# Optimization experiments

Hardware: AMD Instinct MI355X
Metric: run time of the kernel (lower is better)

Reference implementation:

```python
"""Hybrid decoder layer: macaron half-step SwiGLU FFNs around a Hymba-style parallel-head-group token mixer.

The mixer splits its width between two head groups that read the same normalised input:
  A) LongNet-style dilated sliding-window softmax attention (NoPE, causal), mixing the
     dilation configs (128,1), (512,4), (2048,16) weighted by their softmax denominators;
  B) gated DeltaNet (Qwen3-Next style): short causal conv on q/k/v, L2-normalised q/k,
     per-head decay and beta, chunked delta rule, gated RMSNorm on the output.
Inputs: x (BATCH, SEQ, D_MODEL) float32 plus parameters. Output: (BATCH, SEQ, D_MODEL).
"""
import math
import jax, jax.numpy as jnp
from jax import lax
import numpy as np

D_MODEL = 4096
BATCH = 4
SEQ = 2048
DEPTH = 1

D_FF = 11008
ATTN_HEAD_DIM = 128
N_ATTN_HEADS = D_MODEL // (2 * ATTN_HEAD_DIM)
D_ATTN = N_ATTN_HEADS * ATTN_HEAD_DIM
DILATED_CONFIGS = ((128, 1), (512, 4), (2048, 16))
ATTN_BLOCK = 128
DN_HEAD_DIM = 128
N_DN_HEADS = D_MODEL // (2 * DN_HEAD_DIM)
D_DN = N_DN_HEADS * DN_HEAD_DIM
CONV_WIDTH = 4
CHUNK = 64
D_MIX = D_ATTN + D_DN
IN_SPLITS = (D_ATTN, D_ATTN, D_ATTN, 3 * D_DN, D_DN, N_DN_HEADS, N_DN_HEADS)
D_IN_PROJ = sum(IN_SPLITS)
EPS = 1e-6


def _rmsnorm(x, w):
    xf = x.astype(jnp.float32)
    y = xf * lax.rsqrt(jnp.mean(xf * xf, axis=-1, keepdims=True) + EPS)
    return (y * w.astype(jnp.float32)).astype(x.dtype)


def _swiglu(h, w_gate, w_up, w_down):
    return (jax.nn.silu(h @ w_gate) * (h @ w_up)) @ w_down


def _band_attention(q, k, v, steps):
    """Causal sliding window over a (residue-class) sequence: query l sees keys l-steps..l.
    q,k,v: (G, L, H, Dh). Returns running max m (G,L,H), unnormalised numerator (G,L,H,Dh),
    denominator (G,L,H), all float32 and relative to m."""
    G, L, H, Dh = q.shape
    nb = -(-L // ATTN_BLOCK)
    lp = nb * ATTN_BLOCK
    qb = jnp.pad(q, ((0, 0), (0, lp - L), (0, 0), (0, 0))).reshape(G, nb, ATTN_BLOCK, H, Dh)

    def band(t):
        t = jnp.pad(t, ((0, 0), (ATTN_BLOCK, lp - L), (0, 0), (0, 0)))
        t = t.reshape(G, nb + 1, ATTN_BLOCK, H, Dh)
        return jnp.concatenate([t[:, :-1], t[:, 1:]], axis=2)

    kw, vw = band(k), band(v)
    s = jnp.einsum('gnqhd,gnkhd->gnhqk', qb, kw, preferred_element_type=jnp.float32) * (Dh ** -0.5)
    i = jnp.arange(ATTN_BLOCK)[:, None]
    j = jnp.arange(2 * ATTN_BLOCK)[None, :]
    dist = i + ATTN_BLOCK - j
    kpos = jnp.arange(nb)[:, None, None] * ATTN_BLOCK - ATTN_BLOCK + j
    valid = (dist >= 0) & (dist <= steps) & (kpos >= 0)
    s = jnp.where(valid[:, None], s, -jnp.inf)
    m = jnp.max(s, axis=-1, keepdims=True)
    p = jnp.exp(s - m)
    den = jnp.sum(p, axis=-1)
    num = jnp.einsum('gnhqk,gnkhd->gnqhd', p, vw.astype(jnp.float32))
    m = m[..., 0].transpose(0, 1, 3, 2).reshape(G, lp, H)[:, :L]
    den = den.transpose(0, 1, 3, 2).reshape(G, lp, H)[:, :L]
    num = num.reshape(G, lp, H, Dh)[:, :L]
    return m, num, den


def _dilated_attention(q, k, v):
    """q,k,v: (B,S,H,Dh). Query t attends t, t-d, ..., t-window for each (window,d);
    keys gathered by stride via residue classes t = l*d + r; configs merged by denominators."""
    B, S, H, Dh = q.shape
    ms, nums, dens = [], [], []
    for window, d in DILATED_CONFIGS:
        L = S // d

        def to_res(t):
            return t.reshape(B, L, d, H, Dh).transpose(0, 2, 1, 3, 4).reshape(B * d, L, H, Dh)

        def from_res(t):
            rest = t.shape[2:]
            return jnp.swapaxes(t.reshape(B, d, L, *rest), 1, 2).reshape(B, S, *rest)

        m, num, den = _band_attention(to_res(q), to_res(k), to_res(v), window // d)
        ms.append(from_res(m)); nums.append(from_res(num)); dens.append(from_res(den))
    m_all = jnp.stack(ms)
    w = jnp.exp(m_all - jnp.max(m_all, axis=0, keepdims=True))
    num = jnp.sum(w[..., None] * jnp.stack(nums), axis=0)
    den = jnp.sum(w * jnp.stack(dens), axis=0)
    return num / den[..., None]


def _causal_conv(x, w):
    """Depthwise causal conv. x: (B,S,C), w: (CONV_WIDTH, C)."""
    S = x.shape[1]
    xp = jnp.pad(x, ((0, 0), (CONV_WIDTH - 1, 0), (0, 0)))
    return sum(w[i] * xp[:, i:i + S] for i in range(CONV_WIDTH))


def _gated_delta_rule(q, k, v, g, beta):
    """Chunked gated delta rule. q,k: (B,S,H,Dk), v: (B,S,H,Dv), g (log decay), beta: (B,S,H).
    S_t = a_t (I - b_t k_t k_t^T) S_{t-1} + b_t k_t v_t^T,  o_t = S_t^T q_t."""
    B, S, H, Dk = q.shape
    Dv = v.shape[-1]
    N = S // CHUNK

    def chunks(t):
        return jnp.swapaxes(t.reshape(B, N, CHUNK, H, *t.shape[3:]), 2, 3)

    q, k, v, g, beta = (chunks(t.astype(jnp.float32)) for t in (q, k, v, g, beta))
    gc = jnp.cumsum(g, axis=-1)
    idx = jnp.arange(CHUNK)
    incl = idx[:, None] >= idx[None, :]
    strict = idx[:, None] > idx[None, :]
    decay = jnp.exp(jnp.where(incl, gc[..., :, None] - gc[..., None, :], -jnp.inf))
    kb = k * beta[..., None]
    kk = jnp.einsum('bnhid,bnhjd->bnhij', kb, k)
    a = jnp.where(strict, kk * decay, 0.0) + jnp.eye(CHUNK, dtype=jnp.float32)
    rhs = jnp.concatenate([kb * jnp.exp(gc)[..., None], v * beta[..., None]], axis=-1)
    sol = lax.linalg.triangular_solve(a, rhs, left_side=True, lower=True, unit_diagonal=True)
    w_c, u_c = sol[..., :Dk], sol[..., Dk:]
    qk = jnp.einsum('bnhid,bnhjd->bnhij', q, k) * decay
    q_dec = q * jnp.exp(gc)[..., None]
    k_dec = k * jnp.exp(gc[..., -1:] - gc)[..., None]
    g_last = jnp.exp(gc[..., -1])

    def step(state, xs):
        wc, uc, qkc, qdc, kdc, glc = xs
        v_new = uc - jnp.einsum('bhcd,bhdv->bhcv', wc, state)
        o = jnp.einsum('bhcd,bhdv->bhcv', qdc, state) + jnp.einsum('bhij,bhjv->bhiv', qkc, v_new)
        state = state * glc[..., None, None] + jnp.einsum('bhcd,bhcv->bhdv', kdc, v_new)
        return state, o

    xs = tuple(jnp.moveaxis(t, 1, 0) for t in (w_c, u_c, qk, q_dec, k_dec, g_last))
    state0 = jnp.zeros((B, H, Dk, Dv), jnp.float32)
    _, o = lax.scan(step, state0, xs)
    return o.transpose(1, 0, 3, 2, 4).reshape(B, S, H, Dv)


def _hybrid_mixer(h, w_in, conv_w, a_log, dt_bias, dn_norm, w_out):
    B, S, _ = h.shape
    proj = h @ w_in
    cuts = [int(c) for c in np.cumsum(IN_SPLITS)[:-1]]
    aq, ak, av, dqkv, dz, db, da = jnp.split(proj, cuts, axis=-1)
    heads_a = lambda t: t.reshape(B, S, N_ATTN_HEADS, ATTN_HEAD_DIM)
    attn = _dilated_attention(heads_a(aq), heads_a(ak), heads_a(av))
    attn = attn.reshape(B, S, D_ATTN).astype(h.dtype)
    dqkv = jax.nn.silu(_causal_conv(dqkv, conv_w))
    dq, dk, dv = jnp.split(dqkv, 3, axis=-1)
    heads_b = lambda t: t.reshape(B, S, N_DN_HEADS, DN_HEAD_DIM).astype(jnp.float32)
    dq, dk, dv = heads_b(dq), heads_b(dk), heads_b(dv)
    l2 = lambda t: t * lax.rsqrt(jnp.sum(t * t, axis=-1, keepdims=True) + EPS)
    dq = l2(dq) * (DN_HEAD_DIM ** -0.5)
    dk = l2(dk)
    beta = jax.nn.sigmoid(db.astype(jnp.float32))
    g = -jnp.exp(a_log.astype(jnp.float32)) * jax.nn.softplus(da.astype(jnp.float32) + dt_bias.astype(jnp.float32))
    o = _gated_delta_rule(dq, dk, dv, g, beta)
    o = o * lax.rsqrt(jnp.mean(o * o, axis=-1, keepdims=True) + EPS) * dn_norm.astype(jnp.float32)
    o = o * jax.nn.silu(heads_b(dz))
    dn = o.reshape(B, S, D_DN).astype(h.dtype)
    return jnp.concatenate([attn, dn], axis=-1) @ w_out


def setup_inputs(seed: int = 0) -> dict:
    key = jax.random.key(seed)
    ks = jax.random.split(key, 20)
    f32 = jnp.float32
    nrm = lambda k, shape, fan_in: jax.random.normal(k, shape, f32) * fan_in ** -0.5
    gain = lambda k, n: 1.0 + 0.05 * jax.random.normal(k, (n,), f32)
    dt = jnp.exp(jax.random.uniform(ks[9], (N_DN_HEADS,), f32, math.log(1e-3), math.log(1e-1)))
    return {
        "x": jax.random.normal(ks[0], (BATCH, SEQ, D_MODEL), f32),
        "ffn1_norm": gain(ks[1], D_MODEL),
        "ffn1_w_gate": nrm(ks[2], (D_MODEL, D_FF), D_MODEL),
        "ffn1_w_up": nrm(ks[3], (D_MODEL, D_FF), D_MODEL),
        "ffn1_w_down": nrm(ks[4], (D_FF, D_MODEL), D_FF),
        "mix_norm": gain(ks[5], D_MODEL),
        "w_in": nrm(ks[6], (D_MODEL, D_IN_PROJ), D_MODEL),
        "conv_w": nrm(ks[7], (CONV_WIDTH, 3 * D_DN), CONV_WIDTH),
        "a_log": jnp.log(jax.random.uniform(ks[8], (N_DN_HEADS,), f32, 1.0, 16.0)),
        "dt_bias": dt + jnp.log(-jnp.expm1(-dt)),
        "dn_norm": gain(ks[10], DN_HEAD_DIM),
        "w_out": nrm(ks[11], (D_MIX, D_MODEL), D_MIX),
        "ffn2_norm": gain(ks[12], D_MODEL),
        "ffn2_w_gate": nrm(ks[13], (D_MODEL, D_FF), D_MODEL),
        "ffn2_w_up": nrm(ks[14], (D_MODEL, D_FF), D_MODEL),
        "ffn2_w_down": nrm(ks[15], (D_FF, D_MODEL), D_FF),
        "final_norm": gain(ks[16], D_MODEL),
    }


def reference(x, ffn1_norm, ffn1_w_gate, ffn1_w_up, ffn1_w_down, mix_norm, w_in, conv_w,
              a_log, dt_bias, dn_norm, w_out, ffn2_norm, ffn2_w_gate, ffn2_w_up, ffn2_w_down,
              final_norm):
    h = x
    for _ in range(DEPTH):
        h = h + 0.5 * _swiglu(_rmsnorm(h, ffn1_norm), ffn1_w_gate, ffn1_w_up, ffn1_w_down)
        h = h + _hybrid_mixer(_rmsnorm(h, mix_norm), w_in, conv_w, a_log, dt_bias, dn_norm, w_out)
        h = h + 0.5 * _swiglu(_rmsnorm(h, ffn2_norm), ffn2_w_gate, ffn2_w_up, ffn2_w_down)
    return _rmsnorm(h, final_norm)
```

## Files before the change

kernel.hip:

```cpp
#include <hip/hip_runtime.h>
#include <cstdio>
#include <cstdint>

#ifndef ONE_LAUNCH
#define ONE_LAUNCH 1
#endif
#ifndef PROBE_X
#define PROBE_X 0
#endif
#ifndef PROBE_RESETQ
#define PROBE_RESETQ 0
#endif
#ifndef DEFER_AT
#define DEFER_AT 5
#endif
#ifndef PROBE_BARS
#define PROBE_BARS 0
#endif
#ifndef QORDER
#define QORDER 1
#endif
#ifndef PROBE_REP
#define PROBE_REP -1
#endif
// ... 435 lines not shown
        const bf16x8 A0 = __builtin_shufflevector(a0, a1, 0, 1, 2, 3, 4, 5, 6, 7), A1 = __builtin_shufflevector(a2, a3, 0, 1, 2, 3, 4, 5, 6, 7);
        oacc[dt] = __builtin_amdgcn_mfma_f32_32x32x16_bf16(A0, pf0, oacc[dt], 0, 0, 0);
        oacc[dt] = __builtin_amdgcn_mfma_f32_32x32x16_bf16(A1, pf1, oacc[dt], 0, 0, 0);
    }
}
__device__ __forceinline__ void attn_wg(const bf16* PROJ, bf16* CONCAT, int wu, LAS unsigned char* L, int tid, int lane, int wave) {
    const int half = wu & 1, bh = (wu >> 1) & 63, blk = 3 - (wu >> 7), h = bh & 15, b = bh >> 4;
    const int rho = 4 * (wave & 3) + 2 * half + (wave >> 2);
    const int i = lane & 31, hh = lane >> 5, l0 = blk * 32;
    const int tq = 16 * (l0 + i) + rho;
    const size_t rowbase = (size_t)b * SEQ;
    bf16x8 qf[8];
    { const bf16* qp = PROJ + (rowbase + tq) * LDP + PJ_Q + h * HD + 8 * hh;
#pragma unroll
      for (int s = 0; s < 8; ++s) qf[s] = *(const bf16x8*)(qp + 16 * s); }
    f32x16 oacc[4];
#pragma unroll
    for (int dt = 0; dt < 4; ++dt)
#pragma unroll
        for (int r = 0; r < 16; ++r) oacc[dt][r] = 0.f;
    float mrun = -1e30f, lrun = 0.f;
    const int g16 = lane >> 4, i16 = lane & 15;
    const int troff = (4 * (g16 >> 1) + (i16 >> 2)) * 320 + (16 * (g16 & 1) + 4 * (i16 & 3)) * 2;
    const bf16* kbase = PROJ + rowbase * LDP + PJ_K + h * HD;
    const bf16* vbase = PROJ + rowbase * LDP + PJ_V + h * HD;
    constexpr int TILE = ATT_VS_BYTES;
    __syncthreads();
    { const int kA = 512 * blk - 128 > 0 ? 512 * blk - 128 : 0, nt = (512 * blk + 511 - kA) / 32 + 1;
      const int row = tid >> 4, ch = tid & 15, lq = tq;
      u32x4 kr, vr;
      { int tok = kA + row; tok = tok < SEQ - 1 ? tok : SEQ - 1; kr = *(const u32x4*)(kbase + (size_t)tok * LDP + 8 * ch); vr = *(const u32x4*)(vbase + (size_t)tok * LDP + 8 * ch); }
      *(LAS u32x4*)(L + row * 272 + 16 * ch) = kr; *(LAS u32x4*)(L + ATT_KS_BYTES + row * 320 + 16 * ch) = vr;
      __syncthreads();
      for (int j = 0; j < nt; ++j) {
          const bool more = j + 1 < nt;
          if (more) { int tok = kA + 32 * (j + 1) + row; tok = tok < SEQ - 1 ? tok : SEQ - 1; kr = *(const u32x4*)(kbase + (size_t)tok * LDP + 8 * ch); vr = *(const u32x4*)(vbase + (size_t)tok * LDP + 8 * ch); }
          const LAS unsigned char* tb = L + (j & 1) * TILE;
          att_tile(tb, tb + ATT_KS_BYTES, kA + 32 * j, lq, i, hh, troff, qf, oacc, mrun, lrun);
          if (more) { LAS unsigned char* nb = L + ((j + 1) & 1) * TILE; *(LAS u32x4*)(nb + row * 272 + 16 * ch) = kr; *(LAS u32x4*)(nb + ATT_KS_BYTES + row * 320 + 16 * ch) = vr; }
          __syncthreads();
      } }
    { const int kB = 4 * l0 - 128 > 0 ? 4 * l0 - 128 : 0, nt = (4 * l0 + 127 - kB) / 32 + 1;
      const int grp = wave >> 2, tg = tid & 255, row = tg >> 3, ch = 2 * (tg & 7), rd = rho & 3, lq = 4 * (l0 + i) + (rho >> 2);
      LAS unsigned char* gb = L + grp * 2 * TILE;
      u32x4 kr0, kr1, vr0, vr1;
      { int tok = ((kB + row) << 2) + rd; tok = tok < SEQ - 1 ? tok : SEQ - 1; const bf16* kp = kbase + (size_t)tok * LDP + 8 * ch; const bf16* vp = vbase + (size_t)tok * LDP + 8 * ch;
        kr0 = *(const u32x4*)kp; kr1 = *(const u32x4*)(kp + 8); vr0 = *(const u32x4*)vp; vr1 = *(const u32x4*)(vp + 8); }
      { LAS u32x4* kd = (LAS u32x4*)(gb + row * 272 + 16 * ch); kd[0] = kr0; kd[1] = kr1; LAS u32x4* vd = (LAS u32x4*)(gb + ATT_KS_BYTES + row * 320 + 16 * ch); vd[0] = vr0; vd[1] = vr1; }
      __syncthreads();
      for (int j = 0; j < nt; ++j) {
          const bool more = j + 1 < nt;
          if (more) { int tok = ((kB + 32 * (j + 1) + row) << 2) + rd; tok = tok < SEQ - 1 ? tok : SEQ - 1; const bf16* kp = kbase + (size_t)tok * LDP + 8 * ch; const bf16* vp = vbase + (size_t)tok * LDP + 8 * ch;
              kr0 = *(const u32x4*)kp; kr1 = *(const u32x4*)(kp + 8); vr0 = *(const u32x4*)vp; vr1 = *(const u32x4*)(vp + 8); }
          const LAS unsigned char* tb = gb + (j & 1) * TILE;
          att_tile(tb, tb + ATT_KS_BYTES, kB + 32 * j, lq, i, hh, troff, qf, oacc, mrun, lrun);
          if (more) { LAS unsigned char* nb = gb + ((j + 1) & 1) * TILE; LAS u32x4* kd = (LAS u32x4*)(nb + row * 272 + 16 * ch); kd[0] = kr0; kd[1] = kr1;
              LAS u32x4* vd = (LAS u32x4*)(nb + ATT_KS_BYTES + row * 320 + 16 * ch); vd[0] = vr0; vd[1] = vr1; }
          __syncthreads();
      } }
    { const int kC = l0 - 128 > 0 ? l0 - 128 : 0, nt = (l0 + 31 - kC) / 32 + 1, lq = l0 + i;
      LAS unsigned char* wb = L + wave * TILE;
      u32x4 kst[8], vst[8];
#define ATT_LOADC(K0) do { _Pragma("unroll") for (int jj_ = 0; jj_ < 8; ++jj_) { int tok_ = (((K0) + 4 * jj_ + g16) << 4) + rho; tok_ = tok_ < SEQ - 1 ? tok_ : SEQ - 1; \
        kst[jj_] = *(const u32x4*)(kbase + (size_t)tok_ * LDP + 8 * i16); vst[jj_] = *(const u32x4*)(vbase + (size_t)tok_ * LDP + 8 * i16); } } while (0)
      for (int j = 0; j < nt; ++j) {
          ATT_LOADC(kC + 32 * j);
#pragma unroll
          for (int jj = 0; jj < 8; ++jj) { *(LAS u32x4*)(wb + (4 * jj + g16) * 272 + i16 * 16) = kst[jj]; *(LAS u32x4*)(wb + ATT_KS_BYTES + (4 * jj + g16) * 320 + i16 * 16) = vst[jj]; }
          att_tile(wb, wb + ATT_KS_BYTES, kC + 32 * j, lq, i, hh, troff, qf, oacc, mrun, lrun);
      }
#undef ATT_LOADC
    }
    const float inv = 1.0f / lrun;
    bf16* op = CONCAT + (rowbase + tq) * LDD + h * HD + 4 * hh;
#pragma unroll
    for (int dt = 0; dt < 4; ++dt)
#pragma unroll
        for (int g = 0; g < 4; ++g) { u32x2 w; w.x = cvtpk_c(oacc[dt][4 * g] * inv, oacc[dt][4 * g + 1] * inv); w.y = cvtpk_c(oacc[dt][4 * g + 2] * inv, oacc[dt][4 * g + 3] * inv);
            *(u32x2*)(op + 32 * dt + 8 * g) = w; }
}

constexpr int DN_NW = 0, DN_QD = 16896, DN_QK = 33792, DN_KDT = 42496, DN_U = 59904, DN_BLK = 76288;
constexpr int DN_GL = DN_QK + 128, DN_LBLK = 61440;
constexpr int CL_KS = 0, CL_QS = 17408, CL_KT = 34816, CL_VT = 53248, CL_AS = 71680, CL_TW = 89088, CL_TU = 98304, CL_TB = 107520, CL_QK = 116736, CL_TT = 125440, CL_A10 = 128000, CL_GC = 130560, CL_END = 131072;
static_assert(CL_END <= LDSCTL_OFF && 2 * 61440 <= LDSCTL_OFF, "DeltaNet LDS maps");
__device__ __forceinline__ int crow16(int reg, int hh) { return (reg & 3) + 8 * (reg >> 2) + 4 * hh; }
__device__ __forceinline__ bf16x8 ld_perm(const LAS unsigned char* p) {
    const v4i16_t lo = *(const LAS v4i16_t*)p, hi = *(const LAS v4i16_t*)(p + 16); return __builtin_shufflevector(lo, hi, 0, 1, 2, 3, 4, 5, 6, 7); }

__device__ __forceinline__ void dn_chunk_local(int unit, const bf16* PROJ, const float* conv_w, const float* GLOG, const float* BETA, unsigned char* blocks,
                                               LAS unsigned char* L, int tid, int lane, int wave) {
    asm volatile("" : "+v"(tid), "+v"(lane), "+s"(wave));
    const int n = unit & 31, bh = unit >> 5, h = bh & 15, b = bh >> 4, hh = lane >> 5;
    const int m0 = b * SEQ + 64 * n;
    unsigned char* blk = blocks + (size_t)unit * DN_BLK;
    LAS float* cws = (LAS float*)(L + CL_AS);
    LAS float* gcs = (LAS float*)(L + CL_GC); LAS float* betas = gcs + 64;
    for (int e = tid; e < 3 * 4 * 128; e += 512) { const int seg = e >> 9, tap = (e >> 7) & 3, ch = e & 127; cws[e] = conv_w[tap * 6144 + seg * 2048 + h * HD + ch]; }
    float gcv = GLOG[(size_t)(m0 + lane) * 16 + h];
#pragma unroll
    for (int o = 1; o < 64; o <<= 1) { const float t = __shfl_up(gcv, o); if (lane >= o) gcv += t; }
    const float gc_last = __shfl(gcv, 63);
    if (wave == 0) { gcs[lane] = gcv; betas[lane] = BETA[(size_t)(m0 + lane) * 16 + h]; }
    __syncthreads();
    { const int tt = tid >> 3, cg = tid & 7, t = 64 * n + tt;
      const float egc = __expf(__shfl(gcv, tt));
#pragma unroll
      for (int seg = 0; seg < 3; ++seg) {
          float a[16];
#pragma unroll
          for (int e = 0; e < 16; ++e) a[e] = 0.f;
#pragma unroll
          for (int tap = 0; tap < 4; ++tap) { if (t - 3 + tap >= 0) {
              const bf16* pr = PROJ + (size_t)(m0 + tt - 3 + tap) * LDP + PJ_DQKV + seg * 2048 + h * HD + 16 * cg;
              const u32x4 x0 = *(const u32x4*)pr, x1 = *(const u32x4*)(pr + 8);
              const LAS f32x4* w4 = (const LAS f32x4*)(cws + (seg * 4 + tap) * 128 + 16 * cg);
              const f32x4 w0 = w4[0], w1 = w4[1], w2 = w4[2], w3 = w4[3];
              a[0] += w0[0] * bf_lo(x0.x); a[1] += w0[1] * bf_hi(x0.x); a[2] += w0[2] * bf_lo(x0.y); a[3] += w0[3] * bf_hi(x0.y);
              a[4] += w1[0] * bf_lo(x0.z); a[5] += w1[1] * bf_hi(x0.z); a[6] += w1[2] * bf_lo(x0.w); a[7] += w1[3] * bf_hi(x0.w);
              a[8] += w2[0] * bf_lo(x1.x); a[9] += w2[1] * bf_hi(x1.x); a[10] += w2[2] * bf_lo(x1.y); a[11] += w2[3] * bf_hi(x1.y);
              a[12] += w3[0] * bf_lo(x1.z); a[13] += w3[1] * bf_hi(x1.z); a[14] += w3[2] * bf_lo(x1.w); a[15] += w3[3] * bf_hi(x1.w); } }
          float ss = 0.f;
#pragma unroll
          for (int e = 0; e < 16; ++e) { a[e] = pg8::silu_f(a[e]); ss += a[e] * a[e]; }
          if (seg < 2) { ss += __shfl_xor(ss, 1); ss += __shfl_xor(ss, 2); ss += __shfl_xor(ss, 4);
              const float rn = rsqrtf(ss + EPS) * (seg == 0 ? 0.08838834764831845f : 1.0f);
#pragma unroll
              for (int e = 0; e < 16; ++e) a[e] *= rn; }
          if (seg == 0) {
              u32x4 p0, p1; p0.x = cvtpk_c(a[0], a[1]); p0.y = cvtpk_c(a[2], a[3]); p0.z = cvtpk_c(a[4], a[5]); p0.w = cvtpk_c(a[6], a[7]);
              p1.x = cvtpk_c(a[8], a[9]); p1.y = cvtpk_c(a[10], a[11]); p1.z = cvtpk_c(a[12], a[13]); p1.w = cvtpk_c(a[14], a[15]);
              LAS u32x4* qd = (LAS u32x4*)(L + CL_QS + tt * 272 + 32 * cg); qd[0] = p0; qd[1] = p1;
              u32x2* g = (u32x2*)(blk + DN_QD + tt * 264 + 32 * cg);
              u32x2 o; o.x = cvtpk_c(a[0] * egc, a[1] * egc); o.y = cvtpk_c(a[2] * egc, a[3] * egc); g[0] = o;
              o.x = cvtpk_c(a[4] * egc, a[5] * egc); o.y = cvtpk_c(a[6] * egc, a[7] * egc); g[1] = o;
              o.x = cvtpk_c(a[8] * egc, a[9] * egc); o.y = cvtpk_c(a[10] * egc, a[11] * egc); g[2] = o;
              o.x = cvtpk_c(a[12] * egc, a[13] * egc); o.y = cvtpk_c(a[14] * egc, a[15] * egc); g[3] = o;
          } else {
              if (seg == 1) { u32x4 p0, p1; p0.x = cvtpk_c(a[0], a[1]); p0.y = cvtpk_c(a[2], a[3]); p0.z = cvtpk_c(a[4], a[5]); p0.w = cvtpk_c(a[6], a[7]);
                  p1.x = cvtpk_c(a[8], a[9]); p1.y = cvtpk_c(a[10], a[11]); p1.z = cvtpk_c(a[12], a[13]); p1.w = cvtpk_c(a[14], a[15]);
                  LAS u32x4* kd = (LAS u32x4*)(L + CL_KS + tt * 272 + 32 * cg); kd[0] = p0; kd[1] = p1; }
              LAS bf16* tp = (LAS bf16*)(L + (seg == 1 ? CL_KT : CL_VT)) + (16 * cg) * 72 + ((tt + 8 * cg) & 63);
#pragma unroll
              for (int e = 0; e < 16; ++e) tp[e * 72] = (bf16)(cvtpk_c(a[e], 0.f) & 0xffffu);
          }
      } }
    __syncthreads();
    { const int mat = wave >> 2, ti = (wave >> 1) & 1, tj = wave & 1, r = lane & 31;
      f32x16 acc;
#pragma unroll
      for (int i = 0; i < 16; ++i) acc[i] = 0.f;
      if (!(ti == 0 && tj == 1)) {
          const LAS unsigned char* ap = L + (mat == 0 ? CL_KS : CL_QS) + (32 * ti + r) * 272 + 16 * hh;
          const LAS unsigned char* bp = L + CL_KS + (32 * tj + r) * 272 + 16 * hh;
#pragma unroll
          for (int s = 0; s < 8; ++s) acc = __builtin_amdgcn_mfma_f32_32x32x16_bf16(*(const LAS bf16x8*)(ap + 32 * s), *(const LAS bf16x8*)(bp + 32 * s), acc, 0, 0, 0);
      }
      const int j = 32 * tj + r; const float gcj = gcs[j];
#pragma unroll
      for (int reg = 0; reg < 16; ++reg) { const int i = 32 * ti + crow16(reg, hh);
          const float e = (i >= j) ? __expf(gcs[i] - gcj) : 0.f;
          if (mat == 0) { const float val = (i > j) ? betas[i] * acc[reg] * e : 0.f;
              ((LAS float*)(L + CL_AS))[i * 68 + j] = val;
              if (ti == 1 && tj == 0) ((LAS bf16*)(L + CL_A10))[(i - 32) * 40 + j] = (bf16)(cvtpk_c(val, 0.f) & 0xffffu); }
          else ((LAS bf16*)(L + CL_QK))[i * 68 + j] = (bf16)(cvtpk_c(acc[reg] * e, 0.f) & 0xffffu); }
    }
    __syncthreads();
    if (wave == 0) {
        const int half = hh, c = lane & 31, cf = 32 * half + c;
        const LAS float* Ab = (const LAS float*)(L + CL_AS) + (32 * half) * 68 + 32 * half;
        float t[32];
        f32x4 cur[8], nxt[8];
#pragma unroll
        for (int q = 0; q < 8; ++q) { cur[q] = (f32x4){0.f, 0.f, 0.f, 0.f}; nxt[q] = cur[q]; }
#pragma unroll
        for (int i = 0; i < 32; ++i) {
            if (i + 1 < 32) {
#pragma unroll
                for (int j4 = 0; j4 < (i + 4) / 4; ++j4) nxt[j4] = *(const LAS f32x4*)(Ab + (i + 1) * 68 + 4 * j4); }
            float s0 = (i == c) ? 1.f : 0.f, s1 = 0.f;
#pragma unroll
            for (int j4 = 0; j4 < (i + 3) / 4; ++j4) {
#pragma unroll
                for (int e = 0; e < 4; ++e) { const int jj = 4 * j4 + e; if (jj < i) { if (jj & 1) s1 -= cur[j4][e] * t[jj]; else s0 -= cur[j4][e] * t[jj]; } } }
            t[i] = s0 + s1;
#pragma unroll
            for (int q = 0; q < 8; ++q) cur[q] = nxt[q];
            asm volatile("" : "+v"(t[i]) :: "memory");
        }
        const float csu = betas[cf], csw = csu * __expf(gcs[cf]);
        LAS bf16* Tw = (LAS bf16*)(L + CL_TW); LAS bf16* Tu = (LAS bf16*)(L + CL_TU); LAS bf16* Tb = (LAS bf16*)(L + CL_TB);
#pragma unroll
        for (int i = 0; i < 32; ++i) { const int rf = 32 * half + i;
            Tw[rf * 72 + cf] = (bf16)(cvtpk_c(t[i] * csw, 0.f) & 0xffffu); Tu[rf * 72 + cf] = (bf16)(cvtpk_c(t[i] * csu, 0.f) & 0xffffu);
            if (half == 1) { Tb[rf * 72 + cf] = (bf16)(cvtpk_c(t[i], 0.f) & 0xffffu); Tw[i * 72 + cf] = 0; Tu[i * 72 + cf] = 0; } }
        if (half == 0) { LAS u32x4* tt4 = (LAS u32x4*)(L + CL_TT + c * 80);
#pragma unroll
            for (int q = 0; q < 4; ++q) { u32x4 w; w.x = cvtpk_c(t[8 * q], t[8 * q + 1]); w.y = cvtpk_c(t[8 * q + 2], t[8 * q + 3]); w.z = cvtpk_c(t[8 * q + 4], t[8 * q + 5]); w.w = cvtpk_c(t[8 * q + 6], t[8 * q + 7]); tt4[q] = w; } }
        f32x16 xacc, tacc;
#pragma unroll
        for (int i = 0; i < 16; ++i) { xacc[i] = 0.f; tacc[i] = 0.f; }
#pragma unroll
        for (int s = 0; s < 2; ++s) xacc = __builtin_amdgcn_mfma_f32_32x32x16_bf16(*(const LAS bf16x8*)(L + CL_A10 + c * 80 + 32 * s + 16 * hh), *(const LAS bf16x8*)(L + CL_TT + c * 80 + 32 * s + 16 * hh), xacc, 0, 0, 0);
#pragma unroll
        for (int s = 0; s < 2; ++s) tacc = __builtin_amdgcn_mfma_f32_32x32x16_bf16(ld_perm(L + CL_TB + (32 + c) * 144 + (32 + 16 * s + 4 * hh) * 2), pack_step(xacc, s), tacc, 0, 0, 0);
        const float c0u = betas[c], c0w = c0u * __expf(gcs[c]);
#pragma unroll
        for (int reg = 0; reg < 16; ++reg) { const int i = 32 + crow16(reg, hh); const float v = -tacc[reg];
            Tw[i * 72 + c] = (bf16)(cvtpk_c(v * c0w, 0.f) & 0xffffu); Tu[i * 72 + c] = (bf16)(cvtpk_c(v * c0u, 0.f) & 0xffffu); }
    } else {
        const int t7 = tid - 64;
        for (int e = t7; e < 8704 / 8; e += 448) { u32x2 v = *(const LAS u32x2*)(L + CL_QK + 8 * e); if (e == 16) v.x = __float_as_uint(__expf(gc_last)); *(u32x2*)(blk + DN_QK + 8 * e) = v; }
        for (int e = t7; e < 128 * 8; e += 448) { const int dk = e >> 3, c8 = e & 7;
            const u32x4 kk = *(const LAS u32x4*)(L + CL_KT + dk * 144 + 16 * ((c8 + (dk >> 4)) & 7));
            const LAS float* gp = gcs + 8 * c8; float kd[8];
#pragma unroll
            for (int q = 0; q < 8; ++q) kd[q] = __expf(gc_last - gp[q]);
            u32x2 o0, o1; o0.x = cvtpk_c(bf_lo(kk.x) * kd[0], bf_hi(kk.x) * kd[1]); o0.y = cvtpk_c(bf_lo(kk.y) * kd[2], bf_hi(kk.y) * kd[3]);
            o1.x = cvtpk_c(bf_lo(kk.z) * kd[4], bf_hi(kk.z) * kd[5]); o1.y = cvtpk_c(bf_lo(kk.w) * kd[6], bf_hi(kk.w) * kd[7]);
            u32x2* g = (u32x2*)(blk + DN_KDT + dk * 136 + 16 * c8); g[0] = o0; g[1] = o1; }
    }
    __syncthreads();
    { const int r = lane & 31;
      { const int dkt = wave >> 1, it = wave & 1, dk = 32 * dkt + r;
        f32x16 acc;
#pragma unroll
        for (int i = 0; i < 16; ++i) acc[i] = 0.f;
#pragma unroll
        for (int s = 0; s < 4; ++s) acc = __builtin_amdgcn_mfma_f32_32x32x16_bf16(*(const LAS bf16x8*)(L + CL_KT + dk * 144 + 16 * ((2 * s + hh + (dk >> 4)) & 7)),
// ... 163 lines not shown
            if (r_ < 2 * T_GU) { const int wh_ = r_ / T_GU; r_ -= wh_ * T_GU; P0T_SET(x, args.in[2 + wh_], args.in[1], Wgu1, D, FF, 64 * (r_ / (FF / 64)), 64 * (r_ % (FF / 64)), LDD, 256, 128 * wh_); break; } r_ -= 2 * T_GU; \
            if (r_ < T_DN) { P0T_SET(x, args.in[4], nullptr, Wd1, FF, D, 64 * (r_ / (D / 64)), 64 * (r_ % (D / 64)), LDF, 128, 0); break; } r_ -= T_DN; \
            if (r_ < T_IN) { P0T_SET(x, args.in[6], args.in[5], Win, D, NPROJ, 64 * (r_ / NT_IN), 64 * (r_ % NT_IN), LDD, 128, 0); break; } r_ -= T_IN; \
            if (r_ < T_OUT) { P0T_SET(x, args.in[11], nullptr, Wout, D, D, 64 * (r_ / (D / 64)), 64 * (r_ % (D / 64)), LDD, 128, 0); break; } r_ -= T_OUT; \
            if (r_ < 2 * T_GU) { const int wh_ = r_ / T_GU; r_ -= wh_ * T_GU; P0T_SET(x, args.in[13 + wh_], args.in[12], Wgu2, D, FF, 64 * (r_ / (FF / 64)), 64 * (r_ % (FF / 64)), LDD, 256, 128 * wh_); break; } r_ -= 2 * T_GU; \
            P0T_SET(x, args.in[15], nullptr, Wd2, FF, D, 64 * (r_ / (D / 64)), 64 * (r_ % (D / 64)), LDF, 128, 0); } while (0)
#define P0_RUN(first, end, stride) do { if ((first) < (end)) { \
            f32x4 va[16], vb[16]; P0T_DECL(a); P0T_DECL(b); \
            P0T_RESOLVE(a, (first)); p0_load(aW, aN, ak0, an0, lane, va); \
            for (int it = (first); it < (end); it += 2 * (stride)) {             \
                const bool hb = it + (stride) < (end); if (hb) { P0T_RESOLVE(b, it + (stride)); p0_load(bW, bN, bk0, bn0, lane, vb); } \
                p0_finish(aT, aG, aN, ak0, an0, ald, ablk, aoff, lane, va, scr); \
                if (!hb) break; \
                const bool ha = it + 2 * (stride) < (end); if (ha) { P0T_RESOLVE(a, it + 2 * (stride)); p0_load(aW, aN, ak0, an0, lane, va); } \
                p0_finish(bT, bG, bN, bk0, bn0, bld, bblk, boff, lane, vb, scr); \
            } } } while (0)
    if (IN(0)) {
        REFRESH_IDS();
        LAS float* scr = (LAS float*)(L + wave * (64 * 65 * 4));
        P0_RUN(gw, NI0, NGW);
        for (int row = gw; row < M; row += NGW) {
            const f32x4* xr = (const f32x4*)(x + (size_t)row * D) + lane; float s = 0.f;
#pragma unroll
            for (int j = 0; j < 16; ++j) { const f32x4 v = xr[64 * j]; s += (v[0] * v[0] + v[1] * v[1]) + (v[2] * v[2] + v[3] * v[3]);
                u32x2 o; o.x = pk2(v[0], v[1]); o.y = pk2(v[2], v[3]); *(u32x2*)(XB + (size_t)row * LDD + 4 * lane + 256 * j) = o; }
            s = wave_sum(s);
            if (lane == 0) ssq[row] = (unsigned long long)(s * FIXS);
        }
        if (BOTH(0)) GRID_BAR();
    }

    if (IN(1)) {
        REFRESH_IDS();
        pg8::Gemm g{XB, Wgu1, M, 2 * FF, D, LDD, LDD}; pg8::StaticOrder S; S.init(M, 2 * FF, G, bx);
        pg8::EpiGateUp E{ACT, ssq};
        pg8::gemm_phase<pg8::EpiGateUp, pg8::StaticOrder, true, true>(L, g, S, E, wave);
        if (BOTH(1)) GRID_BAR();
    }
    if (IN(2)) {
        REFRESH_IDS();
#if DEFER_AT == 2
        { LAS float* scr = (LAS float*)(L + wave * (64 * 65 * 4)); P0_RUN(NI0 + gw, NITEMS, NGW); __syncthreads(); REFRESH_IDS(); }
#endif
        pg8::Gemm g{ACT, Wd1, M, D, FF, LDF, LDF}; pg8::StaticOrder S; S.init(M, D, G, bx);
        pg8::EpiResid<true> E{x, out, XB, ssq + M, 0.5f};
        pg8::gemm_phase<pg8::EpiResid<true>, pg8::StaticOrder, true, true>(L, g, S, E, wave);
        if (BOTH(2)) GRID_BAR();
    }
    if (IN(3)) {
        REFRESH_IDS();
        {
            for (int rt = bx; rt < M / 32; rt += G) {
                const int r = lane & 31, hh = lane >> 5;
                const bf16* ap = XB + (size_t)(32 * rt + r) * LDD + wave * 512 + 8 * hh;
                const bf16* bp = Win + (size_t)(NPROJ_MAIN + r) * LDD + wave * 512 + 8 * hh;
                f32x16 acc; for (int i = 0; i < 16; ++i) acc[i] = 0.f;
#pragma unroll 8
                for (int kk = 0; kk < 32; ++kk) { const bf16x8 a = *(const bf16x8*)(ap + 16 * kk), b = *(const bf16x8*)(bp + 16 * kk);
                    acc = __builtin_amdgcn_mfma_f32_32x32x16_bf16(a, b, acc, 0, 0, 0); }
                LAS float* red = (LAS float*)L;
                __syncthreads();
#pragma unroll
                for (int i = 0; i < 16; ++i) red[(wave * 64 + lane) * 16 + i] = acc[i];
                __syncthreads();
#pragma unroll
                for (int q = 0; q < 2; ++q) { const int idx = tid + 512 * q, ln = idx >> 4, reg = idx & 15; float s = 0.f;
#pragma unroll
                    for (int w = 0; w < 8; ++w) s += red[(w * 64 + ln) * 16 + reg];
                    const int col = ln & 31, rowi = (reg & 3) + 8 * (reg >> 2) + 4 * (ln >> 5), row = 32 * rt + rowi;
                    const float val = s * pg8::rstd_of(ssq + M, row);
                    if (col < 16) BETA[row * 16 + col] = 1.0f / (1.0f + __expf(-val));
                    else { const int h = col - 16; const float z = val + args.in[9][h]; const float sp = fmaxf(z, 0.f) + log1pf(__expf(-fabsf(z)));
                        GLOG[row * 16 + h] = -__expf(args.in[8][h]) * sp; } }
            }
            __syncthreads();
        }
        pg8::Gemm g{XB, Win, M, NPROJ_MAIN, D, LDD, LDD}; pg8::StaticOrder S; S.init(M, NPROJ_MAIN, G, bx);
        pg8::EpiProj E{PROJ, ssq + M};
        pg8::gemm_phase<pg8::EpiProj, pg8::StaticOrder, true, true>(L, g, S, E, wave);
        if (BOTH(3)) GRID_BAR();
    }
    if (IN(4)) {
        REFRESH_IDS();
        for (int unit = vcu; unit < 2048; unit += G) dn_chunk_local(unit, PROJ, args.in[7], GLOG, BETA, DNB, L, tid, lane, wave);
        if (BOTH(4)) GRID_BAR();
    }
    if (IN(5)) {
        REFRESH_IDS();
        if (vcu < 64) { dn_scan(vcu, DNB, ORAW, L, tid, lane, wave);
            REFRESH_IDS(); dn_gate_rows(vcu, ORAW, PROJ, args.in[10], CONCAT, lane, wave); REFRESH_IDS(); }
        { LAS float* scr = (LAS float*)(L + wave * (64 * 65 * 4));
          for (;;) {
            __syncthreads();
            if (tid == 0) MISC[16] = __hip_atomic_fetch_add(ctl + CW_AQ, 1u, __ATOMIC_RELAXED, __HIP_MEMORY_SCOPE_AGENT);
            __syncthreads();
            constexpr int NB64 = (NCB * 3) / 4, NB16 = (NCB - NB64) * 4;
            const unsigned q = MISC[16]; if (q >= 512u + (DEFER_AT == 5 ? (unsigned)(NB64 + NB16) : 0u)) break;
            REFRESH_IDS();
#if QORDER == 0
            const bool conv = DEFER_AT == 5 ? (q < 1024u ? (q & 1u) != 0u : true) : false; const int idx = DEFER_AT == 5 ? (q < 1024u ? (int)(q >> 1) : (int)(q - 512u)) : (int)q;
#elif QORDER == 1
            const bool conv = q >= 512u; const int idx = conv ? (int)(q - 512u) : (int)q;
#else
            const bool conv = q < (unsigned)NCB; const int idx = conv ? (int)q : (int)(q - (unsigned)NCB);
#endif
            if (!conv) attn_wg(PROJ, CONCAT, idx, L, tid, lane, wave);
            else {
                const bool small = idx >= NB64; const int first = NI0 + (small ? NB64 * 64 + (idx - NB64) * 16 : idx * 64) + wave;
                f32x4 va[16], vb[16]; P0T_DECL(a); P0T_DECL(b);
#define CV_LA(k) do { P0T_RESOLVE(a, first + 8 * (k)); p0_load(aW, aN, ak0, an0, lane, va); } while (0)
#define CV_LB(k) do { P0T_RESOLVE(b, first + 8 * (k)); p0_load(bW, bN, bk0, bn0, lane, vb); } while (0)
#define CV_FA() p0_finish(aT, aG, aN, ak0, an0, ald, ablk, aoff, lane, va, scr)
#define CV_FB() p0_finish(bT, bG, bN, bk0, bn0, bld, bblk, boff, lane, vb, scr)
                if (small) { CV_LA(0); CV_LB(1); CV_FA(); CV_FB(); }
                else { CV_LA(0); CV_LB(1); CV_FA(); CV_LA(2); CV_FB(); CV_LB(3); CV_FA(); CV_LA(4); CV_FB(); CV_LB(5); CV_FA(); CV_LA(6); CV_FB(); CV_LB(7); CV_FA(); CV_FB(); }
#undef CV_LA
#undef CV_LB
#undef CV_FA
#undef CV_FB
            }
          } }
        if (BOTH(5)) GRID_BAR();
    }
    if (IN(7)) {
        REFRESH_IDS();
        pg8::Gemm g{CONCAT, Wout, M, D, D, LDD, LDD}; pg8::StaticOrder S; S.init(M, D, G, bx);
        pg8::EpiResid<true> E{out, out, XB, ssq + 2 * M, 1.0f};
        pg8::gemm_phase<pg8::EpiResid<true>, pg8::StaticOrder, true, true>(L, g, S, E, wave);
        if (BOTH(7)) GRID_BAR();
    }
    if (IN(8)) {
        REFRESH_IDS();
        pg8::Gemm g{XB, Wgu2, M, 2 * FF, D, LDD, LDD}; pg8::StaticOrder S; S.init(M, 2 * FF, G, bx);
        pg8::EpiGateUp E{ACT, ssq + 2 * M};
        pg8::gemm_phase<pg8::EpiGateUp, pg8::StaticOrder, true, true>(L, g, S, E, wave);
        if (BOTH(8)) GRID_BAR();
    }
    if (IN(9)) {
        REFRESH_IDS();
        pg8::Gemm g{ACT, Wd2, M, D, FF, LDF, LDF}; pg8::StaticOrder S; S.init(M, D, G, bx);
        pg8::EpiResid<true, false> E{out, out, XB, ssq + 3 * M, 0.5f};
        pg8::gemm_phase<pg8::EpiResid<true, false>, pg8::StaticOrder, true, true>(L, g, S, E, wave);
        if (BOTH(9)) GRID_BAR();
    }
    if (IN(10)) {
        REFRESH_IDS();
        const float* fn = args.in[16];
        for (int row = gw; row < M; row += NGW) {
            const float rs = pg8::rstd_of(ssq + 3 * M, row);
            const u32x4* hr = (const u32x4*)(XB + (size_t)row * LDD) + lane; f32x4* orow = (f32x4*)(out + (size_t)row * D) + 2 * lane; const f32x4* gp = (const f32x4*)fn + 2 * lane;
#pragma unroll
            for (int j = 0; j < 8; ++j) { const u32x4 hv = hr[64 * j]; const f32x4 g0 = gp[128 * j], g1 = gp[128 * j + 1];
                f32x4 o0, o1; o0[0] = bf_lo(hv.x) * rs * g0[0]; o0[1] = bf_hi(hv.x) * rs * g0[1]; o0[2] = bf_lo(hv.y) * rs * g0[2]; o0[3] = bf_hi(hv.y) * rs * g0[3];
                o1[0] = bf_lo(hv.z) * rs * g1[0]; o1[1] = bf_hi(hv.z) * rs * g1[1]; o1[2] = bf_lo(hv.w) * rs * g1[2]; o1[3] = bf_hi(hv.w) * rs * g1[3];
                orow[128 * j] = o0; orow[128 * j + 1] = o1; }
        }
    }
#if PROBE_BARS
    for (int r = 0; r < PROBE_BARS; ++r) GRID_BAR();
#endif
#if PROBE_X
    if (IN(11)) {
        pg8::Gemm g{XB, Wgu1, M, 2 * FF, D, LDD, LDD}; pg8::StaticOrder S; S.init(M, 2 * FF, G, bx);
        pg8::EpiNull E{(float*)(ws + WS_ORAW)};
        pg8::gemm_phase<pg8::EpiNull, pg8::StaticOrder, true, true>(L, g, S, E, wave);
    }
    if (IN(12)) {
// ... 51 lines not shown
```

Before: 5.229 ms.

## Prefetch next DeltaNet chunk inputs into registers and cache conv weights per head

The DeltaNet chunk-local stage now loads the next unit's conv input rows, log-decay and beta values into registers in the middle of processing the current unit, so global load latency overlaps with the MFMA work that follows. Conv weights are kept in two dedicated LDS slots, indexed by iteration parity, and reloaded only when the head changes, which removes the per-unit weight reload and one barrier. The cost is 24 extra 128-bit registers per thread (more register pressure, possibly lower occupancy) and extra LDS past the previous map end.

Result: no change. 5.229 ms (-0.0%).

```diff
diff --git a/kernel.hip b/kernel.hip
--- a/kernel.hip
+++ b/kernel.hip
@@ -541,27 +541,34 @@
 
 constexpr int DN_NW = 0, DN_QD = 16896, DN_QK = 33792, DN_KDT = 42496, DN_U = 59904, DN_BLK = 76288;
 constexpr int DN_GL = DN_QK + 128, DN_LBLK = 61440;
-constexpr int CL_KS = 0, CL_QS = 17408, CL_KT = 34816, CL_VT = 53248, CL_AS = 71680, CL_TW = 89088, CL_TU = 98304, CL_TB = 107520, CL_QK = 116736, CL_TT = 125440, CL_A10 = 128000, CL_GC = 130560, CL_END = 131072;
+constexpr int CL_KS = 0, CL_QS = 17408, CL_KT = 34816, CL_VT = 53248, CL_AS = 71680, CL_TW = 89088, CL_TU = 98304, CL_TB = 107520, CL_QK = 116736, CL_TT = 125440, CL_A10 = 128000, CL_GC = 130560, CL_CW2 = 131072, CL_END = 131072 + 2 * 6144;
 static_assert(CL_END <= LDSCTL_OFF && 2 * 61440 <= LDSCTL_OFF, "DeltaNet LDS maps");
 __device__ __forceinline__ int crow16(int reg, int hh) { return (reg & 3) + 8 * (reg >> 2) + 4 * hh; }
 __device__ __forceinline__ bf16x8 ld_perm(const LAS unsigned char* p) {
     const v4i16_t lo = *(const LAS v4i16_t*)p, hi = *(const LAS v4i16_t*)(p + 16); return __builtin_shufflevector(lo, hi, 0, 1, 2, 3, 4, 5, 6, 7); }
 
-__device__ __forceinline__ void dn_chunk_local(int unit, const bf16* PROJ, const float* conv_w, const float* GLOG, const float* BETA, unsigned char* blocks,
-                                               LAS unsigned char* L, int tid, int lane, int wave) {
+#define CL_PREFETCH(U_) do { const int n_ = (U_) & 31, bh_ = (U_) >> 5, h_ = bh_ & 15, m0_ = (bh_ >> 4) * SEQ + 64 * n_, tt_ = tid >> 3, cg_ = tid & 7; \
+        _Pragma("unroll") for (int seg_ = 0; seg_ < 3; ++seg_) _Pragma("unroll") for (int tap_ = 0; tap_ < 4; ++tap_) { const int dr_ = (64 * n_ + tt_ - 3 + tap_ >= 0) ? tap_ - 3 : 0; \
+            const bf16* pr_ = PROJ + (size_t)(m0_ + tt_ + dr_) * LDP + PJ_DQKV + seg_ * 2048 + h_ * HD + 16 * cg_; xr[(seg_ * 4 + tap_) * 2] = *(const u32x4*)pr_; xr[(seg_ * 4 + tap_) * 2 + 1] = *(const u32x4*)(pr_ + 8); } \
+        gpre = GLOG[(size_t)(m0_ + lane) * 16 + h_]; bpre = BETA[(size_t)(m0_ + lane) * 16 + h_]; } while (0)
+__device__ __forceinline__ void dn_chunk_local(int unit, int nxt_unit, int slot, int& sh0, int& sh1, u32x4 (&xr)[24], float& gpre, float& bpre, const bf16* PROJ, const float* conv_w, const float* GLOG, const float* BETA,
+                                               unsigned char* blocks, LAS unsigned char* L, int tid, int lane, int wave) {
     asm volatile("" : "+v"(tid), "+v"(lane), "+s"(wave));
     const int n = unit & 31, bh = unit >> 5, h = bh & 15, b = bh >> 4, hh = lane >> 5;
-    const int m0 = b * SEQ + 64 * n;
     unsigned char* blk = blocks + (size_t)unit * DN_BLK;
-    LAS float* cws = (LAS float*)(L + CL_AS);
+    LAS float* cws = (LAS float*)(L + CL_CW2 + slot * 6144);
     LAS float* gcs = (LAS float*)(L + CL_GC); LAS float* betas = gcs + 64;
-    for (int e = tid; e < 3 * 4 * 128; e += 512) { const int seg = e >> 9, tap = (e >> 7) & 3, ch = e & 127; cws[e] = conv_w[tap * 6144 + seg * 2048 + h * HD + ch]; }
-    float gcv = GLOG[(size_t)(m0 + lane) * 16 + h];
+    if ((slot ? sh1 : sh0) != h) {
+        __syncthreads();
+        for (int e = tid; e < 3 * 4 * 128; e += 512) { const int seg = e >> 9, tap = (e >> 7) & 3, ch = e & 127; cws[e] = conv_w[tap * 6144 + seg * 2048 + h * HD + ch]; }
+        if (slot) sh1 = h; else sh0 = h;
+        __syncthreads();
+    }
+    float gcv = gpre;
 #pragma unroll
     for (int o = 1; o < 64; o <<= 1) { const float t = __shfl_up(gcv, o); if (lane >= o) gcv += t; }
     const float gc_last = __shfl(gcv, 63);
-    if (wave == 0) { gcs[lane] = gcv; betas[lane] = BETA[(size_t)(m0 + lane) * 16 + h]; }
-    __syncthreads();
+    if (wave == 0) { gcs[lane] = gcv; betas[lane] = bpre; }
     { const int tt = tid >> 3, cg = tid & 7, t = 64 * n + tt;
       const float egc = __expf(__shfl(gcv, tt));
 #pragma unroll
@@ -571,8 +578,7 @@
           for (int e = 0; e < 16; ++e) a[e] = 0.f;
 #pragma unroll
           for (int tap = 0; tap < 4; ++tap) { if (t - 3 + tap >= 0) {
-              const bf16* pr = PROJ + (size_t)(m0 + tt - 3 + tap) * LDP + PJ_DQKV + seg * 2048 + h * HD + 16 * cg;
-              const u32x4 x0 = *(const u32x4*)pr, x1 = *(const u32x4*)(pr + 8);
+              const u32x4 x0 = xr[(seg * 4 + tap) * 2], x1 = xr[(seg * 4 + tap) * 2 + 1];
               const LAS f32x4* w4 = (const LAS f32x4*)(cws + (seg * 4 + tap) * 128 + 16 * cg);
               const f32x4 w0 = w4[0], w1 = w4[1], w2 = w4[2], w3 = w4[3];
               a[0] += w0[0] * bf_lo(x0.x); a[1] += w0[1] * bf_hi(x0.x); a[2] += w0[2] * bf_lo(x0.y); a[3] += w0[3] * bf_hi(x0.y);
@@ -604,6 +610,7 @@
               for (int e = 0; e < 16; ++e) tp[e * 72] = (bf16)(cvtpk_c(a[e], 0.f) & 0xffffu);
           }
       } }
+    CL_PREFETCH(nxt_unit);
     __syncthreads();
     { const int mat = wave >> 2, ti = (wave >> 1) & 1, tj = wave & 1, r = lane & 31;
       f32x16 acc;
@@ -933,7 +940,10 @@
     }
     if (IN(4)) {
         REFRESH_IDS();
-        for (int unit = vcu; unit < 2048; unit += G) dn_chunk_local(unit, PROJ, args.in[7], GLOG, BETA, DNB, L, tid, lane, wave);
+        { u32x4 xr[24]; float gpre, bpre; int sh0 = -1, sh1 = -1, it = 0;
+          CL_PREFETCH(vcu);
+          for (int unit = vcu; unit < 2048; unit += G, ++it) { const int nxt = unit + G < 2048 ? unit + G : unit;
+              dn_chunk_local(unit, nxt, it & 1, sh0, sh1, xr, gpre, bpre, PROJ, args.in[7], GLOG, BETA, DNB, L, tid, lane, wave); } }
         if (BOTH(4)) GRID_BAR();
     }
     if (IN(5)) {
```
